# Kernel tuning notes

Measured on AMD Instinct MI355X. Metric: run time of the kernel, lower is better.

## Reference

```python
"""Hybrid decoder trunk: DEPTH layers of a Hymba-style parallel-head-group block
with a Conformer-style macaron FFN pair and memory cross-attention.

Per layer (pre-RMSNorm before every sub-layer, plain residual adds):
  x += 1/2 * SwiGLU_1(RMSNorm(x))
  h  = RMSNorm(x); z = h @ W_in   (one combined projection, columns split among head groups)
       group A (short gated conv, 8 channel groups x 64): y_A = B * causal_dwconv3(C * V)
       group B (forgetting attention, 8 heads x 64):     softmax(q k^T / sqrt(d) + c_t - c_s), c = cumsum log sigmoid(f)
       y = concat(RMSNorm(y_A), RMSNorm(y_B)) @ W_out
  x += y
  x += CrossAttn(RMSNorm(x), RMSNorm(mem))   (4 heads over 256 memory tokens)
  x += 1/2 * SwiGLU_2(RMSNorm(x))
Output: RMSNorm(x).

Inputs: x (BATCH, SEQ, D_MODEL), mem (BATCH, 256, D_MODEL), per-layer weights stacked on a
leading DEPTH axis. Output: (BATCH, SEQ, D_MODEL).
"""
import jax, jax.numpy as jnp
from jax import lax

D_MODEL = 1024
BATCH = 1
SEQ = 16384
DEPTH = 2

MIX_WIDTH = D_MODEL
CONV_WIDTH = MIX_WIDTH // 2
ATT_WIDTH = MIX_WIDTH - CONV_WIDTH
HEAD_DIM = 64
N_ATT_HEADS = ATT_WIDTH // HEAD_DIM
CONV_K = 3
N_MEM = 256
N_XHEADS = 4
XHEAD_DIM = D_MODEL // N_XHEADS
D_FF = 2816
Q_BLOCK = 128
EPS = 1e-6
IN_COLS = 3 * CONV_WIDTH + 3 * ATT_WIDTH + N_ATT_HEADS
SPLITS = [CONV_WIDTH, 2 * CONV_WIDTH, 3 * CONV_WIDTH,
          3 * CONV_WIDTH + ATT_WIDTH, 3 * CONV_WIDTH + 2 * ATT_WIDTH,
          3 * CONV_WIDTH + 3 * ATT_WIDTH]


def rmsnorm(x, g):
    xf = x.astype(jnp.float32)
    y = xf * lax.rsqrt(jnp.mean(xf * xf, axis=-1, keepdims=True) + EPS)
    return (y * g.astype(jnp.float32)).astype(x.dtype)


def swiglu(h, w_gu, w_down):
    gate, up = jnp.split(h @ w_gu, 2, axis=-1)
    return (jax.nn.silu(gate) * up) @ w_down


def causal_depthwise_conv(u, w):
    kern = w[:, None, :].astype(u.dtype)
    return lax.conv_general_dilated(
        u, kern, window_strides=(1,), padding=[(CONV_K - 1, 0)],
        dimension_numbers=('NWC', 'WIO', 'NWC'), feature_group_count=u.shape[-1])


def forgetting_attention(q, k, v, log_f):
    B, S, H, Dh = q.shape
    nb = S // Q_BLOCK
    scale = Dh ** -0.5
    c = jnp.cumsum(log_f, axis=1).transpose(0, 2, 1)
    qb = q.reshape(B, nb, Q_BLOCK, H, Dh).transpose(1, 0, 3, 2, 4)
    cqb = c.reshape(B, H, nb, Q_BLOCK).transpose(2, 0, 1, 3)
    kpos = jnp.arange(S)

    def block(args):
        i, q_i, cq_i = args
        s = jnp.einsum('bhqd,bkhd->bhqk', q_i, k,
                       preferred_element_type=jnp.float32) * scale
        s = s + cq_i[..., None] - c[:, :, None, :]
        qpos = i * Q_BLOCK + jnp.arange(Q_BLOCK)
        mask = kpos[None, :] <= qpos[:, None]
        s = jnp.where(mask, s, -jnp.inf)
        p = jax.nn.softmax(s, axis=-1)
        return jnp.einsum('bhqk,bkhd->bqhd', p.astype(v.dtype), v)

    out = lax.map(block, (jnp.arange(nb), qb, cqb))
    return out.transpose(1, 0, 2, 3, 4).reshape(B, S, H * Dh)


def memory_cross_attention(h, m, w_q, w_kv, w_o):
    B, S, _ = h.shape
    M = m.shape[1]
    q = (h @ w_q).reshape(B, S, N_XHEADS, XHEAD_DIM)
    k, v = jnp.split(m @ w_kv, 2, axis=-1)
    k = k.reshape(B, M, N_XHEADS, XHEAD_DIM)
    v = v.reshape(B, M, N_XHEADS, XHEAD_DIM)
    s = jnp.einsum('bshd,bmhd->bhsm', q, k,
                   preferred_element_type=jnp.float32) * (XHEAD_DIM ** -0.5)
    p = jax.nn.softmax(s, axis=-1)
    o = jnp.einsum('bhsm,bmhd->bshd', p.astype(v.dtype), v).reshape(B, S, D_MODEL)
    return o @ w_o


def setup_inputs(seed: int = 0) -> dict:
    key = jax.random.key(seed)
    ks = jax.random.split(key, 24)
    f32 = jnp.float32

    def w(k, shape, fan_in):
        return jax.random.normal(k, shape, f32) * (fan_in ** -0.5)

    def gain(k, shape):
        return 1.0 + 0.1 * jax.random.normal(k, shape, f32)

    return {
        "x": jax.random.normal(ks[0], (BATCH, SEQ, D_MODEL), f32),
        "mem": jax.random.normal(ks[1], (BATCH, N_MEM, D_MODEL), f32),
        "g_ffn1": gain(ks[2], (DEPTH, D_MODEL)),
        "w_ffn1_gu": w(ks[3], (DEPTH, D_MODEL, 2 * D_FF), D_MODEL),
        "w_ffn1_down": w(ks[4], (DEPTH, D_FF, D_MODEL), D_FF),
        "g_mix": gain(ks[5], (DEPTH, D_MODEL)),
        "w_mix_in": w(ks[6], (DEPTH, D_MODEL, IN_COLS), D_MODEL),
        "w_conv": w(ks[7], (DEPTH, CONV_K, CONV_WIDTH), CONV_K),
        "b_f": 2.0 + 0.5 * jax.random.normal(ks[8], (DEPTH, N_ATT_HEADS), f32),
        "g_conv_out": gain(ks[9], (DEPTH, CONV_WIDTH)),
        "g_att_out": gain(ks[10], (DEPTH, ATT_WIDTH)),
        "w_mix_out": w(ks[11], (DEPTH, MIX_WIDTH, D_MODEL), MIX_WIDTH),
        "g_xattn": gain(ks[12], (DEPTH, D_MODEL)),
        "g_mem": gain(ks[13], (DEPTH, D_MODEL)),
        "w_xq": w(ks[14], (DEPTH, D_MODEL, D_MODEL), D_MODEL),
        "w_xkv": w(ks[15], (DEPTH, D_MODEL, 2 * D_MODEL), D_MODEL),
        "w_xo": w(ks[16], (DEPTH, D_MODEL, D_MODEL), D_MODEL),
        "g_ffn2": gain(ks[17], (DEPTH, D_MODEL)),
        "w_ffn2_gu": w(ks[18], (DEPTH, D_MODEL, 2 * D_FF), D_MODEL),
        "w_ffn2_down": w(ks[19], (DEPTH, D_FF, D_MODEL), D_FF),
        "g_final": gain(ks[20], (D_MODEL,)),
    }


def reference(x, mem, g_ffn1, w_ffn1_gu, w_ffn1_down, g_mix, w_mix_in, w_conv, b_f,
              g_conv_out, g_att_out, w_mix_out, g_xattn, g_mem, w_xq, w_xkv, w_xo,
              g_ffn2, w_ffn2_gu, w_ffn2_down, g_final):
    B, S, _ = x.shape
    for l in range(DEPTH):
        x = x + 0.5 * swiglu(rmsnorm(x, g_ffn1[l]), w_ffn1_gu[l], w_ffn1_down[l])

        h = rmsnorm(x, g_mix[l])
        z = h @ w_mix_in[l]
        zb, zc, zv, zq, zk, zval, zf = jnp.split(z, SPLITS, axis=-1)

        y_conv = zb * causal_depthwise_conv(zc * zv, w_conv[l])

        log_f = jax.nn.log_sigmoid((zf + b_f[l]).astype(jnp.float32))
        q = zq.reshape(B, S, N_ATT_HEADS, HEAD_DIM)
        k = zk.reshape(B, S, N_ATT_HEADS, HEAD_DIM)
        v = zval.reshape(B, S, N_ATT_HEADS, HEAD_DIM)
        y_att = forgetting_attention(q, k, v, log_f)

        y = jnp.concatenate([rmsnorm(y_conv, g_conv_out[l]),
                             rmsnorm(y_att, g_att_out[l])], axis=-1)
        x = x + y @ w_mix_out[l]

        x = x + memory_cross_attention(rmsnorm(x, g_xattn[l]), rmsnorm(mem, g_mem[l]),
                                       w_xq[l], w_xkv[l], w_xo[l])

        x = x + 0.5 * swiglu(rmsnorm(x, g_ffn2[l]), w_ffn2_gu[l], w_ffn2_down[l])
    return rmsnorm(x, g_final)
```

## Files before the change

### kernel.hip

```cpp
#include <hip/hip_runtime.h>
#include <hip/hip_cooperative_groups.h>
#include <cstdio>
#include <cstdint>
#include <cmath>
typedef unsigned wt_u32x4 __attribute__((ext_vector_type(4)));
__device__ __forceinline__ void store16_wt(void* p, wt_u32x4 v) { asm volatile("global_store_dwordx4 %0, %1, off sc1\n\ts_nop 1" :: "v"(p), "v"(v) : "memory"); }
__device__ __forceinline__ float lane_get(float v, int src_lane) { return __builtin_bit_cast(float, __builtin_amdgcn_ds_bpermute(src_lane << 2, __builtin_bit_cast(int, v))); }
namespace pg8 {
#define PG8_LAS __attribute__((address_space(3)))
typedef unsigned short bf16_t;
typedef short bf16x8 __attribute__((ext_vector_type(8)));
typedef float f32x4 __attribute__((ext_vector_type(4)));
typedef unsigned u32x4 __attribute__((ext_vector_type(4)));
constexpr int BM = 256, BK = 64, HALF = 128, HTB = HALF * BK * 2  , STAGE_BYTES = 8 * HTB, NXCD = 8, WGM = 8;

__host__ __device__ __forceinline__ int lds_byte(int r, int c) { const int st = (r >> 4) * 2 + (c >> 5), rr = r & 15, cc = c & 31, ob = rr * 64 + cc * 2; return st * 1024 + (ob ^ (((ob >> 9) & 1) << 5)); }
__host__ __device__ __forceinline__ void stage_rc(int b, int& R, int& C) { const int st = b / 1024, sb = b % 1024, swz = sb ^ (((sb >> 9) & 1) << 5); R = (st >> 1) * 16 + swz / 64; C = (st & 1) * 32 + (swz % 64) / 2; }
__host__ __device__ __forceinline__ int perm32(int rho) { const int n = rho >> 4, i = rho & 15; return 8 * (i >> 2) + 4 * n + (i & 3); }

struct Unit { int pm, pn; };
struct Gemm { const bf16_t* A; const bf16_t* Bt; int M, N, K; int lda, ldb; long a_pn, b_pn; };

struct StaticOrder {
    int nM, nN, nwg, G, c;
// ... 497 lines not shown
  for(;t+5<NT;t+=2){
    STEP(pB0,pB1,pA0,pA1,t,true,true,true);     WAIT_BAR(2); RESC(); ROT();
    STEP(pA0,pA1,pB0,pB1,t+1,true,true,true);   WAIT_BAR(2); RESC(); ROT();
  }
  #undef CMASK
  #define CMASK(P0,P1,t) do{int jb_=(t)-(NT-4); if(jb_>=0)cmask(P0,P1,jb_,qrel,hi);}while(0)
  #define ENDW(tt) do{ if((tt)+3<NT){WAIT_BAR(2);} else if((tt)+2<NT){WAIT_BAR(1);} else {WAIT_BAR(0);} }while(0)
  for(;t+1<NT;t+=2){
    STEP(pB0,pB1,pA0,pA1,t,(t+3<NT),(t+1<NT),(t+1<NT));       ENDW(t);   RESC(); ROT();
    STEP(pA0,pA1,pB0,pB1,t+1,(t+4<NT),(t+2<NT),(t+2<NT));     ENDW(t+1); RESC(); ROT();
  }
  STEP(pB0,pB1,pA0,pA1,NT-1,false,false,false); RESC();
  { float sacc=pB0[0]+pB0[1]; _Pragma("unroll") for(int r=2;r<16;++r)sacc+=pB0[r]; _Pragma("unroll") for(int r=0;r<16;++r)sacc+=pB1[r]; l_reg+=sacc;
    pw0=(u32x4){PKW(pB0,0),PKW(pB0,2),PKW(pB0,4),PKW(pB0,6)};pw1=(u32x4){PKW(pB0,8),PKW(pB0,10),PKW(pB0,12),PKW(pB0,14)};pw2=(u32x4){PKW(pB1,0),PKW(pB1,2),PKW(pB1,4),PKW(pB1,6)};pw3=(u32x4){PKW(pB1,8),PKW(pB1,10),PKW(pB1,12),PKW(pB1,14)};
    SBAR(); pv(o,(int)(unsigned)(uintptr_t)vp0+sl_cur,PAF(0),PAF(1),PAF(2),PAF(3)); }
  #undef PKW
  #undef PAF
  #undef VFR
  #undef PIN
  #undef MX3
  #undef GAPA
  #undef GAPB
  #undef EX
  #undef VRD
  #undef KRD
  #undef STEP
  #undef ENDW
  {auto rr=__builtin_amdgcn_permlane32_swap(__float_as_uint(l_reg),__float_as_uint(l_reg),false,false);l_reg=__uint_as_float(rr[0])+__uint_as_float(rr[1]);}
  if(hi==0)wsf[32+r32]=l_reg;asm volatile("s_waitcnt lgkmcnt(0)":::"memory");
  float rli[16];
  #pragma unroll
  for(int r=0;r<16;++r)rli[r]=__builtin_amdgcn_rcpf(wsf[32+crow(r,hi)]);
  bf16*Ow=O+(rowbase+q0+wid*QBLK)*(long)odm+h*D;
  { bf16*stg=(bf16*)(shm+LDS_OST)+wid*2048;
    #pragma unroll
    for(int r=0;r<16;++r){const int orow=crow(r,hi);
      #pragma unroll
      for(int d0=0;d0<2;++d0)stg[orow*64+d0*32+r32]=__float2bfloat16(o[d0][r]*rli[r]);}
    asm volatile("s_waitcnt lgkmcnt(0)":::"memory");
    #pragma unroll
    for(int i=0;i<4;++i){const int row=i*8+(lane>>3),ch=lane&7; const u32x4 v=*(const u32x4*)(stg+row*64+ch*8); ATTN_STORE16(Ow+(long)row*odm+ch*8,v);} }
  asm volatile("s_waitcnt lgkmcnt(0)\n\ts_barrier":::"memory");
  #undef DMA_K
  #undef DMA_V
  #undef CMASK
  #undef LOADB
  #undef LOADB1
  #undef START
  #undef RESC
  #undef ROT
}
constexpr int ATTN_LDS_BYTES=LDS_BYTES;
struct AttnTensors { const bf16* Q; const bf16* K; const bf16* V; bf16* O; const float* cl; const float* ctot; const float* kpart; int odm; };
template<int THRL> __device__ __forceinline__ void attn_phase(char*lds,const AttnTensors&T,int G,int vcu,int tid){
  constexpr int NP=NHEAD*NQB/2;
  for(int L=vcu;L<2*NP;L+=G){ const int p=L%NP, s=p%(NQB/2), qb=(L<NP)?(NQB-1-s):s, h=(L<NP)?p/(NQB/2):((p/(NQB/2)+NHEAD/2)%NHEAD);
    attn_unit<THRL>(0,h,qb,T.Q,T.K,T.V,T.O,T.cl+(long)h*SEQ,T.ctot+(long)h*(SEQ/64),T.kpart,lds,tid,T.odm); }
}
#undef SBAR
#undef WAIT_BAR
}

namespace cg = cooperative_groups;
#define LAS __attribute__((address_space(3)))
typedef unsigned short bfr;
typedef unsigned v4u __attribute__((ext_vector_type(4)));
typedef float f32x4 __attribute__((ext_vector_type(4)));
constexpr int M = 16384, D = 1024, FF = 2816, NGU = 2 * FF, ZP = 3072, INC = 3080, NMEM = 256, NH = 8, CW = 512, DEPTH = 2;
constexpr float EPS = 1e-6f, LOG2E = 1.4426950408889634f;
constexpr size_t KiB = 1024, MiB = 1u << 20;
constexpr size_t WS_MEMN = 0, WS_KMEM = 512 * KiB, WS_VT = 1024 * KiB, WS_MEMKV_L = 1 * MiB;
constexpr size_t WS_CL = 3 * MiB, WS_CTOT = 3 * MiB + 512 * KiB, WS_WF = 3 * MiB + 768 * KiB, WS_KPART = 3 * MiB + 576 * KiB, WS_BAR = 3 * MiB + 640 * KiB, WS_PCNT = 3 * MiB + 656 * KiB,     WS_STATS = 4 * MiB;
constexpr size_t WS_W = 8 * MiB, W_LAYER = 49 * MiB;
constexpr size_t OFF_GU1 = 0, OFF_D1 = 11 * MiB, OFF_MI = 16 * MiB + 512 * KiB, OFF_MO = 22 * MiB + 512 * KiB, OFF_XQ = 24 * MiB + 512 * KiB, OFF_XKV = 26 * MiB + 512 * KiB,
                 OFF_XO = 30 * MiB + 512 * KiB, OFF_GU2 = 32 * MiB + 512 * KiB, OFF_D2 = 43 * MiB + 512 * KiB;
static_assert(OFF_D2 + (size_t)D * FF * 2 == W_LAYER && OFF_D1 == (size_t)NGU * D * 2, "weight map");
constexpr size_t WS_XB = 106 * MiB, WS_BIG = 138 * MiB, WS_END = 234 * MiB;
constexpr int RSTD_OFF = 139264;
constexpr int LDS_MISC = 155648 - 64;
constexpr int LDS_BYTES = 155648;
static_assert(attn_body::LDS_BYTES <= LDS_MISC && pg8::STAGE_BYTES <= LDS_MISC, "LDS map");
static_assert(attn_body::LDS_BYTES <= LDS_BYTES && pg8::STAGE_BYTES <= LDS_BYTES, "LDS map");

__device__ __forceinline__ float wave_sum(float v, int lane) {
#pragma unroll
    for (int o = 1; o < 64; o <<= 1) v += lane_get(v, lane ^ o);
    return v;
}
__device__ __forceinline__ unsigned f2bf(float f) { unsigned u = __builtin_bit_cast(unsigned, f); return (u + 0x7fffu + ((u >> 16) & 1u)) >> 16; }
__device__ __forceinline__ unsigned pk2(float lo, float hi) { return f2bf(lo) | (f2bf(hi) << 16); }
__device__ __forceinline__ float bf_lo(unsigned u) { return __builtin_bit_cast(float, u << 16); }
__device__ __forceinline__ float bf_hi(unsigned u) { return __builtin_bit_cast(float, u & 0xffff0000u); }

constexpr int TR_SCR_BYTES = 17408;
__device__ __forceinline__ void p0_transpose_item(const float* W, int srcN, int K, int ndst, bfr* WT, LAS float* scr, int item, int lane, const float* g, int mode, float wsc = 1.0f) {
    const int nblk = ndst / 64, kb = item / nblk, nb = item % nblk, k0 = 64 * kb, n0 = 64 * nb;
    int sc = n0; if (mode == 1) { const int tile = n0 >> 8, loc = n0 & 255; sc = (loc < 128) ? (tile * 128 + loc) : (FF + tile * 128 + loc - 128); }
    const float* src = W + (size_t)k0 * srcN + sc + lane;
    float v[64];
#pragma unroll
    for (int kk = 0; kk < 64; ++kk) v[kk] = src[(size_t)kk * srcN];
    if (g) {
#pragma unroll
        for (int kk = 0; kk < 64; ++kk) v[kk] *= g[k0 + kk] * wsc; }
    else if (wsc != 1.0f) {
#pragma unroll
        for (int kk = 0; kk < 64; ++kk) v[kk] *= wsc; }
#pragma unroll
    for (int kk = 0; kk < 64; ++kk) scr[kk * 65 + lane] = v[kk];
// ... 250 lines not shown
    if (threadIdx.x < 16) ((LAS unsigned*)(lds + LDS_MISC))[threadIdx.x] = 0u;
    __syncthreads();
    XcdBarrier xbar; xbar.bar = nullptr; xbar.x = 0; xbar.st = nullptr;
    if (hi - lo > 1) xbar = xcd_barrier_post((unsigned*)(a.ws + WS_BAR), (volatile LAS unsigned*)(lds + LDS_MISC));
    if (hi < 0) cg::this_grid().sync();
#define PH_BEGIN if (ph >= lo && ph < hi) { int tid = threadIdx.x, zz_ = 0; asm volatile("" : "+v"(tid), "+v"(zz_)); \
    unsigned char* const ws = opaque_p(a.ws, zz_); float* const out = opaque_p(a.out, zz_); const int G = opaque_s((int)gridDim.x, zz_), bx = opaque_s((int)blockIdx.x, zz_); \
    const int lane = tid & 63, wave = __builtin_amdgcn_readfirstlane(tid >> 6), vcu = (G % 8 == 0) ? (bx % 8) * (G / 8) + bx / 8 : bx, gw = bx * 8 + wave, NGW = G * 8; \
    (void)lane; (void)vcu; (void)gw; (void)NGW; \
    bfr* const xb = (bfr*)(ws + WS_XB); bfr* const big = (bfr*)(ws + WS_BIG); bfr* const memn = (bfr*)(ws + WS_MEMN); \
    bfr* const act = big; bfr* const z = big; bfr* const qx = big; bfr* const Pb = big + (size_t)M * D; bfr* const ox = big + 2 * (size_t)M * D; \
    float* const cl = (float*)(ws + WS_CL); float* const ctot = (float*)(ws + WS_CTOT); float* const stats = (float*)(ws + WS_STATS); (void)stats; \
    const unsigned char* const wl = ws + WS_W + (size_t)l * W_LAYER; bfr* const kmem = (bfr*)(ws + WS_KMEM + (size_t)l * WS_MEMKV_L); bfr* const vt = (bfr*)(ws + WS_VT + (size_t)l * WS_MEMKV_L); \
    (void)xb; (void)memn; (void)act; (void)z; (void)qx; (void)Pb; (void)ox; (void)cl; (void)ctot; (void)wl; (void)kmem; (void)vt;
#define PH_END   if (ph + 1 < hi) xcd_barrier(xbar); } ++ph;
    using pg8::Gemm; using pg8::StaticOrder; using pg8::gemm_phase;

    { const int l = 0; PH_BEGIN { In in;
#pragma unroll
        for (int i = 0; i < 21; ++i) in.p[i] = a.in[i];
        prologue_phase(in, out, ws, lds, gw, NGW, wave, lane); } PH_END }

    { constexpr int l = 0; constexpr int f = 0;
            PH_BEGIN {
                const Gemm g{xb, (const bfr*)(wl + (f ? OFF_GU2 : OFF_GU1)), M, NGU, D, D, D, 0, 256L * D}; StaticOrder S; S.init(M, NGU, G, bx);
                const pg8::EpiSwiglu E{act, FF, (const LAS float*)(lds + RSTD_OFF)}; pg8::fill_rstd_table((LAS float*)(lds + RSTD_OFF), stats, S, tid);
                if (f == 0 && bx == 0 && tid < 16) ((float*)(ws + WS_KPART))[tid] = 0.f;
                gemm_phase<pg8::EpiSwiglu, StaticOrder, true, true>(lds, g, S, E, tid);
                { In in;
#pragma unroll
                    for (int i = 0; i < 21; ++i) in.p[i] = a.in[i];
                    convert_in_idle_slot<1 + 2 * l + f>(in, ws, lds, bx, G, wave, lane); __syncthreads(); }
                if (f == 0) {
                    const Gemm gk{memn, (const bfr*)(wl + OFF_XKV), NMEM, D, D, D, D, 0, 256L * D}; StaticOrder Sk; Sk.init(NMEM, D, G, (bx + G - 128 % G) % G);
                    const pg8::EpiScaleBf16 Ek{kmem, D, 1.f, 0, 0, 1.f, nullptr, true};
                    gemm_phase<pg8::EpiScaleBf16, StaticOrder, true, true>(lds, gk, Sk, Ek, tid);
                    const Gemm gv{(const bfr*)(wl + OFF_XKV) + (size_t)D * D, memn, D, NMEM, D, D, D, 0, 256L * D}; StaticOrder Sv; Sv.init(D, NMEM, G, (bx + G - 132 % G) % G);
                    const pg8::EpiScaleBf16 Ev{vt, NMEM, 1.f, 0, 0, 1.f, nullptr, true};
                    gemm_phase<pg8::EpiScaleBf16, StaticOrder, true, true>(lds, gv, Sv, Ev, tid);
                } } PH_END
            PH_BEGIN {
                const Gemm g{act, (const bfr*)(wl + (f ? OFF_D2 : OFF_D1)), M, D, FF, FF, FF, 0, 256L * FF}; StaticOrder S; S.init(M, D, G, bx);
                const pg8::EpiResid E{xb, D, stats};
                gemm_phase<pg8::EpiResid, StaticOrder, true, true>(lds, g, S, E, tid); } PH_END
            if (f == 0) {
                PH_BEGIN {
                    const Gemm g{xb, (const bfr*)(wl + OFF_MI), M, ZP, D, D, D, 0, 256L * D}; StaticOrder S; S.init(M, ZP, G, bx);
                    const pg8::EpiMixIn E{z, ZP, attn_body::C2, (float*)(ws + WS_KPART), (const LAS float*)(lds + RSTD_OFF)}; pg8::fill_rstd_table((LAS float*)(lds + RSTD_OFF), stats, S, tid);
                    gemm_phase<pg8::EpiMixIn, StaticOrder, true, true>(lds, g, S, E, tid);
                    fgate_phase(xb, (const float*)(ws + WS_WF) + (size_t)l * NH * D, a.in[8] + l * NH, cl, ctot, (LAS float*)lds, bx, G, tid, lane, wave);
                    } PH_END
                PH_BEGIN {
                    const attn_body::AttnTensors AT{(const attn_body::bf16*)(z + 3 * CW), (const attn_body::bf16*)(z + 4 * CW), (const attn_body::bf16*)(z + 5 * CW), (attn_body::bf16*)(z + 3 * CW), cl, ctot, (const float*)(ws + WS_KPART), ZP};
                    attn_body::attn_phase<32>((char*)lds_raw, AT, G, vcu, tid);
                    } PH_END
                PH_BEGIN {
                    const Gemm g{z + 4 * CW, (const bfr*)(wl + OFF_MO), M, D, D, ZP, D, 0, 256L * D}; StaticOrder S; S.init(M, D, G, bx);
                    { pg8::Unit u0; if (S.next(0, u0)) { const int pb = (u0.pm * 256 + u0.pn * 64) / 2;
                        mixnorm_phase(z, a.in[7] + (size_t)l * 3 * CW, a.in[9] + l * CW, a.in[10] + l * CW, pb + wave, pb + 32, 8, lane);
                        panel_sync((unsigned*)(ws + WS_PCNT) + (2 * l + 0) * 4096 + 64 * u0.pm); } }
                    const pg8::EpiResid E{xb, D, stats};
                    gemm_phase<pg8::EpiResid, StaticOrder, true, true>(lds, g, S, E, tid); } PH_END
                PH_BEGIN {
                    const Gemm g{xb, (const bfr*)(wl + OFF_XQ), M, D, D, D, D, 0, 256L * D}; StaticOrder S; S.init(M, D, G, bx);
                    const pg8::EpiScaleBf16 E{qx, D, 0.0625f * LOG2E, 0, 0, 1.f, stats, false};
                    gemm_phase<pg8::EpiScaleBf16, StaticOrder, true, true>(lds, g, S, E, tid);
                    asm volatile("s_waitcnt vmcnt(0)" ::: "memory"); __builtin_amdgcn_fence(__ATOMIC_RELEASE, "workgroup"); __syncthreads(); __builtin_amdgcn_fence(__ATOMIC_ACQUIRE, "workgroup");
                    const Gemm gs{qx, kmem, M, D, 256, D, D, 256, 256};
                    const pg8::EpiSoftmax Es{Pb, D};
                    gemm_phase<pg8::EpiSoftmax, StaticOrder, false, true>(lds, gs, S, Es, tid);
                    asm volatile("s_waitcnt vmcnt(0)" ::: "memory"); __builtin_amdgcn_fence(__ATOMIC_RELEASE, "workgroup"); __syncthreads(); __builtin_amdgcn_fence(__ATOMIC_ACQUIRE, "workgroup");
                    const Gemm go{Pb, vt, M, D, 256, D, 256, 256, 256L * 256};
                    const pg8::EpiScaleBf16 Eo{ox, D, 1.f, 0, 0, 1.f, nullptr, true};
                    gemm_phase<pg8::EpiScaleBf16, StaticOrder, true, true>(lds, go, S, Eo, tid);
                    { pg8::Unit u0; if (S.next(0, u0)) panel_sync((unsigned*)(ws + WS_PCNT) + (2 * l + 1) * 4096 + 64 * u0.pm); }
                    const Gemm gx{ox, (const bfr*)(wl + OFF_XO), M, D, D, D, D, 0, 256L * D};
                    const pg8::EpiResid Ex{xb, D, stats};
                    gemm_phase<pg8::EpiResid, StaticOrder, true, true>(lds, gx, S, Ex, tid); } PH_END
            }
    }
    { constexpr int l = 0; constexpr int f = 1;
            PH_BEGIN {
                const Gemm g{xb, (const bfr*)(wl + (f ? OFF_GU2 : OFF_GU1)), M, NGU, D, D, D, 0, 256L * D}; StaticOrder S; S.init(M, NGU, G, bx);
                const pg8::EpiSwiglu E{act, FF, (const LAS float*)(lds + RSTD_OFF)}; pg8::fill_rstd_table((LAS float*)(lds + RSTD_OFF), stats, S, tid);
                if (f == 0 && bx == 0 && tid < 16) ((float*)(ws + WS_KPART))[tid] = 0.f;
                gemm_phase<pg8::EpiSwiglu, StaticOrder, true, true>(lds, g, S, E, tid);
                { In in;
#pragma unroll
                    for (int i = 0; i < 21; ++i) in.p[i] = a.in[i];
                    convert_in_idle_slot<1 + 2 * l + f>(in, ws, lds, bx, G, wave, lane); __syncthreads(); }
                if (f == 0) {
                    const Gemm gk{memn, (const bfr*)(wl + OFF_XKV), NMEM, D, D, D, D, 0, 256L * D}; StaticOrder Sk; Sk.init(NMEM, D, G, (bx + G - 128 % G) % G);
                    const pg8::EpiScaleBf16 Ek{kmem, D, 1.f, 0, 0, 1.f, nullptr, true};
                    gemm_phase<pg8::EpiScaleBf16, StaticOrder, true, true>(lds, gk, Sk, Ek, tid);
                    const Gemm gv{(const bfr*)(wl + OFF_XKV) + (size_t)D * D, memn, D, NMEM, D, D, D, 0, 256L * D}; StaticOrder Sv; Sv.init(D, NMEM, G, (bx + G - 132 % G) % G);
                    const pg8::EpiScaleBf16 Ev{vt, NMEM, 1.f, 0, 0, 1.f, nullptr, true};
                    gemm_phase<pg8::EpiScaleBf16, StaticOrder, true, true>(lds, gv, Sv, Ev, tid);
                } } PH_END
            PH_BEGIN {
                const Gemm g{act, (const bfr*)(wl + (f ? OFF_D2 : OFF_D1)), M, D, FF, FF, FF, 0, 256L * FF}; StaticOrder S; S.init(M, D, G, bx);
                const pg8::EpiResid E{xb, D, stats};
                gemm_phase<pg8::EpiResid, StaticOrder, true, true>(lds, g, S, E, tid); } PH_END
            if (f == 0) {
                PH_BEGIN {
                    const Gemm g{xb, (const bfr*)(wl + OFF_MI), M, ZP, D, D, D, 0, 256L * D}; StaticOrder S; S.init(M, ZP, G, bx);
                    const pg8::EpiMixIn E{z, ZP, attn_body::C2, (float*)(ws + WS_KPART), (const LAS float*)(lds + RSTD_OFF)}; pg8::fill_rstd_table((LAS float*)(lds + RSTD_OFF), stats, S, tid);
                    gemm_phase<pg8::EpiMixIn, StaticOrder, true, true>(lds, g, S, E, tid);
                    fgate_phase(xb, (const float*)(ws + WS_WF) + (size_t)l * NH * D, a.in[8] + l * NH, cl, ctot, (LAS float*)lds, bx, G, tid, lane, wave);
                    } PH_END
                PH_BEGIN {
                    const attn_body::AttnTensors AT{(const attn_body::bf16*)(z + 3 * CW), (const attn_body::bf16*)(z + 4 * CW), (const attn_body::bf16*)(z + 5 * CW), (attn_body::bf16*)(z + 3 * CW), cl, ctot, (const float*)(ws + WS_KPART), ZP};
                    attn_body::attn_phase<32>((char*)lds_raw, AT, G, vcu, tid);
                    } PH_END
                PH_BEGIN {
                    const Gemm g{z + 4 * CW, (const bfr*)(wl + OFF_MO), M, D, D, ZP, D, 0, 256L * D}; StaticOrder S; S.init(M, D, G, bx);
                    { pg8::Unit u0; if (S.next(0, u0)) { const int pb = (u0.pm * 256 + u0.pn * 64) / 2;
                        mixnorm_phase(z, a.in[7] + (size_t)l * 3 * CW, a.in[9] + l * CW, a.in[10] + l * CW, pb + wave, pb + 32, 8, lane);
                        panel_sync((unsigned*)(ws + WS_PCNT) + (2 * l + 0) * 4096 + 64 * u0.pm); } }
                    const pg8::EpiResid E{xb, D, stats};
                    gemm_phase<pg8::EpiResid, StaticOrder, true, true>(lds, g, S, E, tid); } PH_END
                PH_BEGIN {
                    const Gemm g{xb, (const bfr*)(wl + OFF_XQ), M, D, D, D, D, 0, 256L * D}; StaticOrder S; S.init(M, D, G, bx);
                    const pg8::EpiScaleBf16 E{qx, D, 0.0625f * LOG2E, 0, 0, 1.f, stats, false};
                    gemm_phase<pg8::EpiScaleBf16, StaticOrder, true, true>(lds, g, S, E, tid);
                    asm volatile("s_waitcnt vmcnt(0)" ::: "memory"); __builtin_amdgcn_fence(__ATOMIC_RELEASE, "workgroup"); __syncthreads(); __builtin_amdgcn_fence(__ATOMIC_ACQUIRE, "workgroup");
                    const Gemm gs{qx, kmem, M, D, 256, D, D, 256, 256};
                    const pg8::EpiSoftmax Es{Pb, D};
                    gemm_phase<pg8::EpiSoftmax, StaticOrder, false, true>(lds, gs, S, Es, tid);
                    asm volatile("s_waitcnt vmcnt(0)" ::: "memory"); __builtin_amdgcn_fence(__ATOMIC_RELEASE, "workgroup"); __syncthreads(); __builtin_amdgcn_fence(__ATOMIC_ACQUIRE, "workgroup");
                    const Gemm go{Pb, vt, M, D, 256, D, 256, 256, 256L * 256};
                    const pg8::EpiScaleBf16 Eo{ox, D, 1.f, 0, 0, 1.f, nullptr, true};
                    gemm_phase<pg8::EpiScaleBf16, StaticOrder, true, true>(lds, go, S, Eo, tid);
                    { pg8::Unit u0; if (S.next(0, u0)) panel_sync((unsigned*)(ws + WS_PCNT) + (2 * l + 1) * 4096 + 64 * u0.pm); }
                    const Gemm gx{ox, (const bfr*)(wl + OFF_XO), M, D, D, D, D, 0, 256L * D};
                    const pg8::EpiResid Ex{xb, D, stats};
                    gemm_phase<pg8::EpiResid, StaticOrder, true, true>(lds, gx, S, Ex, tid); } PH_END
            }
    }
    { constexpr int l = 1; constexpr int f = 0;
            PH_BEGIN {
                const Gemm g{xb, (const bfr*)(wl + (f ? OFF_GU2 : OFF_GU1)), M, NGU, D, D, D, 0, 256L * D}; StaticOrder S; S.init(M, NGU, G, bx);
                const pg8::EpiSwiglu E{act, FF, (const LAS float*)(lds + RSTD_OFF)}; pg8::fill_rstd_table((LAS float*)(lds + RSTD_OFF), stats, S, tid);
                if (f == 0 && bx == 0 && tid < 16) ((float*)(ws + WS_KPART))[tid] = 0.f;
                gemm_phase<pg8::EpiSwiglu, StaticOrder, true, true>(lds, g, S, E, tid);
                { In in;
#pragma unroll
                    for (int i = 0; i < 21; ++i) in.p[i] = a.in[i];
                    convert_in_idle_slot<1 + 2 * l + f>(in, ws, lds, bx, G, wave, lane); __syncthreads(); }
                if (f == 0) {
                    const Gemm gk{memn, (const bfr*)(wl + OFF_XKV), NMEM, D, D, D, D, 0, 256L * D}; StaticOrder Sk; Sk.init(NMEM, D, G, (bx + G - 128 % G) % G);
                    const pg8::EpiScaleBf16 Ek{kmem, D, 1.f, 0, 0, 1.f, nullptr, true};
                    gemm_phase<pg8::EpiScaleBf16, StaticOrder, true, true>(lds, gk, Sk, Ek, tid);
                    const Gemm gv{(const bfr*)(wl + OFF_XKV) + (size_t)D * D, memn, D, NMEM, D, D, D, 0, 256L * D}; StaticOrder Sv; Sv.init(D, NMEM, G, (bx + G - 132 % G) % G);
                    const pg8::EpiScaleBf16 Ev{vt, NMEM, 1.f, 0, 0, 1.f, nullptr, true};
                    gemm_phase<pg8::EpiScaleBf16, StaticOrder, true, true>(lds, gv, Sv, Ev, tid);
                } } PH_END
            PH_BEGIN {
                const Gemm g{act, (const bfr*)(wl + (f ? OFF_D2 : OFF_D1)), M, D, FF, FF, FF, 0, 256L * FF}; StaticOrder S; S.init(M, D, G, bx);
                const pg8::EpiResid E{xb, D, stats};
                gemm_phase<pg8::EpiResid, StaticOrder, true, true>(lds, g, S, E, tid); } PH_END
            if (f == 0) {
                PH_BEGIN {
                    const Gemm g{xb, (const bfr*)(wl + OFF_MI), M, ZP, D, D, D, 0, 256L * D}; StaticOrder S; S.init(M, ZP, G, bx);
                    const pg8::EpiMixIn E{z, ZP, attn_body::C2, (float*)(ws + WS_KPART), (const LAS float*)(lds + RSTD_OFF)}; pg8::fill_rstd_table((LAS float*)(lds + RSTD_OFF), stats, S, tid);
                    gemm_phase<pg8::EpiMixIn, StaticOrder, true, true>(lds, g, S, E, tid);
                    fgate_phase(xb, (const float*)(ws + WS_WF) + (size_t)l * NH * D, a.in[8] + l * NH, cl, ctot, (LAS float*)lds, bx, G, tid, lane, wave);
                    } PH_END
                PH_BEGIN {
                    const attn_body::AttnTensors AT{(const attn_body::bf16*)(z + 3 * CW), (const attn_body::bf16*)(z + 4 * CW), (const attn_body::bf16*)(z + 5 * CW), (attn_body::bf16*)(z + 3 * CW), cl, ctot, (const float*)(ws + WS_KPART), ZP};
                    attn_body::attn_phase<32>((char*)lds_raw, AT, G, vcu, tid);
                    } PH_END
                PH_BEGIN {
                    const Gemm g{z + 4 * CW, (const bfr*)(wl + OFF_MO), M, D, D, ZP, D, 0, 256L * D}; StaticOrder S; S.init(M, D, G, bx);
                    { pg8::Unit u0; if (S.next(0, u0)) { const int pb = (u0.pm * 256 + u0.pn * 64) / 2;
                        mixnorm_phase(z, a.in[7] + (size_t)l * 3 * CW, a.in[9] + l * CW, a.in[10] + l * CW, pb + wave, pb + 32, 8, lane);
                        panel_sync((unsigned*)(ws + WS_PCNT) + (2 * l + 0) * 4096 + 64 * u0.pm); } }
                    const pg8::EpiResid E{xb, D, stats};
                    gemm_phase<pg8::EpiResid, StaticOrder, true, true>(lds, g, S, E, tid); } PH_END
                PH_BEGIN {
                    const Gemm g{xb, (const bfr*)(wl + OFF_XQ), M, D, D, D, D, 0, 256L * D}; StaticOrder S; S.init(M, D, G, bx);
                    const pg8::EpiScaleBf16 E{qx, D, 0.0625f * LOG2E, 0, 0, 1.f, stats, false};
                    gemm_phase<pg8::EpiScaleBf16, StaticOrder, true, true>(lds, g, S, E, tid);
                    asm volatile("s_waitcnt vmcnt(0)" ::: "memory"); __builtin_amdgcn_fence(__ATOMIC_RELEASE, "workgroup"); __syncthreads(); __builtin_amdgcn_fence(__ATOMIC_ACQUIRE, "workgroup");
                    const Gemm gs{qx, kmem, M, D, 256, D, D, 256, 256};
                    const pg8::EpiSoftmax Es{Pb, D};
                    gemm_phase<pg8::EpiSoftmax, StaticOrder, false, true>(lds, gs, S, Es, tid);
                    asm volatile("s_waitcnt vmcnt(0)" ::: "memory"); __builtin_amdgcn_fence(__ATOMIC_RELEASE, "workgroup"); __syncthreads(); __builtin_amdgcn_fence(__ATOMIC_ACQUIRE, "workgroup");
                    const Gemm go{Pb, vt, M, D, 256, D, 256, 256, 256L * 256};
                    const pg8::EpiScaleBf16 Eo{ox, D, 1.f, 0, 0, 1.f, nullptr, true};
                    gemm_phase<pg8::EpiScaleBf16, StaticOrder, true, true>(lds, go, S, Eo, tid);
                    { pg8::Unit u0; if (S.next(0, u0)) panel_sync((unsigned*)(ws + WS_PCNT) + (2 * l + 1) * 4096 + 64 * u0.pm); }
                    const Gemm gx{ox, (const bfr*)(wl + OFF_XO), M, D, D, D, D, 0, 256L * D};
                    const pg8::EpiResid Ex{xb, D, stats};
                    gemm_phase<pg8::EpiResid, StaticOrder, true, true>(lds, gx, S, Ex, tid); } PH_END
            }
    }
    { constexpr int l = 1; constexpr int f = 1;
            PH_BEGIN {
                const Gemm g{xb, (const bfr*)(wl + (f ? OFF_GU2 : OFF_GU1)), M, NGU, D, D, D, 0, 256L * D}; StaticOrder S; S.init(M, NGU, G, bx);
                const pg8::EpiSwiglu E{act, FF, (const LAS float*)(lds + RSTD_OFF)}; pg8::fill_rstd_table((LAS float*)(lds + RSTD_OFF), stats, S, tid);
                if (f == 0 && bx == 0 && tid < 16) ((float*)(ws + WS_KPART))[tid] = 0.f;
                gemm_phase<pg8::EpiSwiglu, StaticOrder, true, true>(lds, g, S, E, tid);
                { In in;
#pragma unroll
                    for (int i = 0; i < 21; ++i) in.p[i] = a.in[i];
                    convert_in_idle_slot<1 + 2 * l + f>(in, ws, lds, bx, G, wave, lane); __syncthreads(); }
                if (f == 0) {
                    const Gemm gk{memn, (const bfr*)(wl + OFF_XKV), NMEM, D, D, D, D, 0, 256L * D}; StaticOrder Sk; Sk.init(NMEM, D, G, (bx + G - 128 % G) % G);
                    const pg8::EpiScaleBf16 Ek{kmem, D, 1.f, 0, 0, 1.f, nullptr, true};
                    gemm_phase<pg8::EpiScaleBf16, StaticOrder, true, true>(lds, gk, Sk, Ek, tid);
                    const Gemm gv{(const bfr*)(wl + OFF_XKV) + (size_t)D * D, memn, D, NMEM, D, D, D, 0, 256L * D}; StaticOrder Sv; Sv.init(D, NMEM, G, (bx + G - 132 % G) % G);
                    const pg8::EpiScaleBf16 Ev{vt, NMEM, 1.f, 0, 0, 1.f, nullptr, true};
                    gemm_phase<pg8::EpiScaleBf16, StaticOrder, true, true>(lds, gv, Sv, Ev, tid);
                } } PH_END
            PH_BEGIN {
                const Gemm g{act, (const bfr*)(wl + (f ? OFF_D2 : OFF_D1)), M, D, FF, FF, FF, 0, 256L * FF}; StaticOrder S; S.init(M, D, G, bx);
                const pg8::EpiResid E{xb, D, stats};
                gemm_phase<pg8::EpiResid, StaticOrder, true, true>(lds, g, S, E, tid); } PH_END
            if (f == 0) {
                PH_BEGIN {
                    const Gemm g{xb, (const bfr*)(wl + OFF_MI), M, ZP, D, D, D, 0, 256L * D}; StaticOrder S; S.init(M, ZP, G, bx);
                    const pg8::EpiMixIn E{z, ZP, attn_body::C2, (float*)(ws + WS_KPART), (const LAS float*)(lds + RSTD_OFF)}; pg8::fill_rstd_table((LAS float*)(lds + RSTD_OFF), stats, S, tid);
                    gemm_phase<pg8::EpiMixIn, StaticOrder, true, true>(lds, g, S, E, tid);
                    fgate_phase(xb, (const float*)(ws + WS_WF) + (size_t)l * NH * D, a.in[8] + l * NH, cl, ctot, (LAS float*)lds, bx, G, tid, lane, wave);
                    } PH_END
                PH_BEGIN {
                    const attn_body::AttnTensors AT{(const attn_body::bf16*)(z + 3 * CW), (const attn_body::bf16*)(z + 4 * CW), (const attn_body::bf16*)(z + 5 * CW), (attn_body::bf16*)(z + 3 * CW), cl, ctot, (const float*)(ws + WS_KPART), ZP};
                    attn_body::attn_phase<32>((char*)lds_raw, AT, G, vcu, tid);
                    } PH_END
                PH_BEGIN {
                    const Gemm g{z + 4 * CW, (const bfr*)(wl + OFF_MO), M, D, D, ZP, D, 0, 256L * D}; StaticOrder S; S.init(M, D, G, bx);
                    { pg8::Unit u0; if (S.next(0, u0)) { const int pb = (u0.pm * 256 + u0.pn * 64) / 2;
                        mixnorm_phase(z, a.in[7] + (size_t)l * 3 * CW, a.in[9] + l * CW, a.in[10] + l * CW, pb + wave, pb + 32, 8, lane);
                        panel_sync((unsigned*)(ws + WS_PCNT) + (2 * l + 0) * 4096 + 64 * u0.pm); } }
                    const pg8::EpiResid E{xb, D, stats};
                    gemm_phase<pg8::EpiResid, StaticOrder, true, true>(lds, g, S, E, tid); } PH_END
                PH_BEGIN {
                    const Gemm g{xb, (const bfr*)(wl + OFF_XQ), M, D, D, D, D, 0, 256L * D}; StaticOrder S; S.init(M, D, G, bx);
                    const pg8::EpiScaleBf16 E{qx, D, 0.0625f * LOG2E, 0, 0, 1.f, stats, false};
                    gemm_phase<pg8::EpiScaleBf16, StaticOrder, true, true>(lds, g, S, E, tid);
                    asm volatile("s_waitcnt vmcnt(0)" ::: "memory"); __builtin_amdgcn_fence(__ATOMIC_RELEASE, "workgroup"); __syncthreads(); __builtin_amdgcn_fence(__ATOMIC_ACQUIRE, "workgroup");
                    const Gemm gs{qx, kmem, M, D, 256, D, D, 256, 256};
                    const pg8::EpiSoftmax Es{Pb, D};
                    gemm_phase<pg8::EpiSoftmax, StaticOrder, false, true>(lds, gs, S, Es, tid);
                    asm volatile("s_waitcnt vmcnt(0)" ::: "memory"); __builtin_amdgcn_fence(__ATOMIC_RELEASE, "workgroup"); __syncthreads(); __builtin_amdgcn_fence(__ATOMIC_ACQUIRE, "workgroup");
                    const Gemm go{Pb, vt, M, D, 256, D, 256, 256, 256L * 256};
                    const pg8::EpiScaleBf16 Eo{ox, D, 1.f, 0, 0, 1.f, nullptr, true};
                    gemm_phase<pg8::EpiScaleBf16, StaticOrder, true, true>(lds, go, S, Eo, tid);
                    { pg8::Unit u0; if (S.next(0, u0)) panel_sync((unsigned*)(ws + WS_PCNT) + (2 * l + 1) * 4096 + 64 * u0.pm); }
                    const Gemm gx{ox, (const bfr*)(wl + OFF_XO), M, D, D, D, D, 0, 256L * D};
                    const pg8::EpiResid Ex{xb, D, stats};
                    gemm_phase<pg8::EpiResid, StaticOrder, true, true>(lds, gx, S, Ex, tid); } PH_END
            }
    }
    { const int l = 0; PH_BEGIN final_phase(xb, out, a.in[20], gw, NGW, lane); PH_END }
#undef PH_BEGIN
#undef PH_END
}

extern "C" void kernel_launch(void* const* d_in, const int* in_sizes, int n_in, void* d_out, int out_size, void* d_ws, size_t ws_size, hipStream_t stream) {
    static int grid = 0;
    if (grid == 0) {
        if (n_in != 21 || out_size != M * D || ws_size < WS_END) { fprintf(stderr, "kernel_launch: unexpected problem (n_in %d, out %d, ws %zu)\n", n_in, out_size, ws_size); grid = -1; return; }
        int dev = 0, cus = 0, per_cu = 0;
        hipGetDevice(&dev); hipDeviceGetAttribute(&cus, hipDeviceAttributeMultiprocessorCount, dev);
        if (hipFuncSetAttribute((const void*)mk_fwd, hipFuncAttributeMaxDynamicSharedMemorySize, LDS_BYTES) != hipSuccess) { fprintf(stderr, "kernel_launch: hipFuncSetAttribute(%d B LDS) failed\n", LDS_BYTES); }
        if (hipOccupancyMaxActiveBlocksPerMultiprocessor(&per_cu, (const void*)mk_fwd, 512, LDS_BYTES) != hipSuccess || per_cu < 1) { fprintf(stderr, "kernel_launch: occupancy query says %d\n", per_cu); per_cu = 1; }
        (void)hipGetLastError();
        grid = cus;
        if (grid != 256) fprintf(stderr, "kernel_launch: %d CUs; built for 256\n", grid);
    }
    if (grid < 0) return;
    Args a{};
    for (int i = 0; i < 21; ++i) a.in[i] = (const float*)d_in[i];
    a.out = (float*)d_out; a.ws = (unsigned char*)d_ws;
#if MK_ONE_LAUNCH
    a.ph_lo = 0; a.ph_hi = NPH;
    if (hipMemsetAsync((char*)d_ws + WS_BAR, 0, 80 * KiB, stream) != hipSuccess) { fprintf(stderr, "kernel_launch: memset of the barrier words failed\n"); return; }
    void* args[] = {&a};
    hipError_t e = hipLaunchCooperativeKernel((const void*)mk_fwd, dim3(grid), dim3(512), args, LDS_BYTES, stream);
    if (e != hipSuccess) fprintf(stderr, "kernel_launch: cooperative launch failed: %s (grid %d)\n", hipGetErrorString(e), grid);
#else
    for (int p = 0; p < NPH; ++p) { a.ph_lo = p; a.ph_hi = p + 1; hipLaunchKernelGGL(mk_fwd, dim3(grid), dim3(512), LDS_BYTES, stream, a); }
#endif
}
```

Baseline: 1.704 ms.

## Pair attention heads by forget-bias rank to balance work across CUs

When the grid has 256 workgroups, each group of 32 workgroups gets a fixed pair of attention heads. The pair is chosen by ranking the forget-gate biases at runtime, so the head with the k-th smallest bias is paired with the k-th largest. Heads with stronger decay presumably skip more key blocks, so the intent is to even out per-workgroup load and cut tail imbalance in the attention phase. The workgroup-scoped release/acquire fences between the cross-attention sub-GEMMs are also replaced by a single-thread agent-scope acquire between two barriers. That changes the memory-ordering guarantees and adds an extra barrier.

```diff
diff --git a/kernel.hip b/kernel.hip
--- a/kernel.hip
+++ b/kernel.hip
@@ -573,9 +573,9 @@
 }
 constexpr int ATTN_LDS_BYTES=LDS_BYTES;
 struct AttnTensors { const bf16* Q; const bf16* K; const bf16* V; bf16* O; const float* cl; const float* ctot; const float* kpart; int odm; };
-template<int THRL> __device__ __forceinline__ void attn_phase(char*lds,const AttnTensors&T,int G,int vcu,int tid){
+template<int THRL> __device__ __forceinline__ void attn_phase(char*lds,const AttnTensors&T,int G,int vcu,int tid,int hA,int hB){
   constexpr int NP=NHEAD*NQB/2;
-  for(int L=vcu;L<2*NP;L+=G){ const int p=L%NP, s=p%(NQB/2), qb=(L<NP)?(NQB-1-s):s, h=(L<NP)?p/(NQB/2):((p/(NQB/2)+NHEAD/2)%NHEAD);
+  for(int L=vcu;L<2*NP;L+=G){ const int p=L%NP, s=p%(NQB/2), qb=(L<NP)?(NQB-1-s):s, h=(hA>=0)?((L<NP)?hA:hB):((L<NP)?p/(NQB/2):((p/(NQB/2)+NHEAD/2)%NHEAD));
     attn_unit<THRL>(0,h,qb,T.Q,T.K,T.V,T.O,T.cl+(long)h*SEQ,T.ctot+(long)h*(SEQ/64),T.kpart,lds,tid,T.odm); }
 }
 #undef SBAR
@@ -932,7 +932,17 @@
                     } PH_END
                 PH_BEGIN {
                     const attn_body::AttnTensors AT{(const attn_body::bf16*)(z + 3 * CW), (const attn_body::bf16*)(z + 4 * CW), (const attn_body::bf16*)(z + 5 * CW), (attn_body::bf16*)(z + 3 * CW), cl, ctot, (const float*)(ws + WS_KPART), ZP};
-                    attn_body::attn_phase<32>((char*)lds_raw, AT, G, vcu, tid);
+                    int hA = -1, hB = -1;
+                    if (G == 256) { const int hs = vcu >> 5; float bv[NH];
+#pragma unroll
+                        for (int j = 0; j < NH; ++j) bv[j] = __builtin_bit_cast(float, __builtin_amdgcn_readfirstlane(__builtin_bit_cast(int, a.in[8][l * NH + j])));
+#pragma unroll
+                        for (int j = 0; j < NH; ++j) { int rank = 0;
+#pragma unroll
+                            for (int k = 0; k < NH; ++k) rank += ((bv[k] < bv[j]) || (bv[k] == bv[j] && k < j)) ? 1 : 0;
+                            if (rank == hs) hA = j; if (rank == NH - 1 - hs) hB = j; }
+                        hA = __builtin_amdgcn_readfirstlane(hA); hB = __builtin_amdgcn_readfirstlane(hB); }
+                    attn_body::attn_phase<32>((char*)lds_raw, AT, G, vcu, tid, hA, hB);
                     } PH_END
                 PH_BEGIN {
                     const Gemm g{z + 4 * CW, (const bfr*)(wl + OFF_MO), M, D, D, ZP, D, 0, 256L * D}; StaticOrder S; S.init(M, D, G, bx);
@@ -945,11 +955,11 @@
                     const Gemm g{xb, (const bfr*)(wl + OFF_XQ), M, D, D, D, D, 0, 256L * D}; StaticOrder S; S.init(M, D, G, bx);
                     const pg8::EpiScaleBf16 E{qx, D, 0.0625f * LOG2E, 0, 0, 1.f, stats, false};
                     gemm_phase<pg8::EpiScaleBf16, StaticOrder, true, true>(lds, g, S, E, tid);
-                    asm volatile("s_waitcnt vmcnt(0)" ::: "memory"); __builtin_amdgcn_fence(__ATOMIC_RELEASE, "workgroup"); __syncthreads(); __builtin_amdgcn_fence(__ATOMIC_ACQUIRE, "workgroup");
+                    asm volatile("s_waitcnt vmcnt(0)" ::: "memory"); __syncthreads(); if (tid == 0) { __builtin_amdgcn_fence(__ATOMIC_ACQUIRE, "agent"); asm volatile("s_waitcnt vmcnt(0)" ::: "memory"); } __syncthreads();
                     const Gemm gs{qx, kmem, M, D, 256, D, D, 256, 256};
                     const pg8::EpiSoftmax Es{Pb, D};
                     gemm_phase<pg8::EpiSoftmax, StaticOrder, false, true>(lds, gs, S, Es, tid);
-                    asm volatile("s_waitcnt vmcnt(0)" ::: "memory"); __builtin_amdgcn_fence(__ATOMIC_RELEASE, "workgroup"); __syncthreads(); __builtin_amdgcn_fence(__ATOMIC_ACQUIRE, "workgroup");
+                    asm volatile("s_waitcnt vmcnt(0)" ::: "memory"); __syncthreads(); if (tid == 0) { __builtin_amdgcn_fence(__ATOMIC_ACQUIRE, "agent"); asm volatile("s_waitcnt vmcnt(0)" ::: "memory"); } __syncthreads();
                     const Gemm go{Pb, vt, M, D, 256, D, 256, 256, 256L * 256};
                     const pg8::EpiScaleBf16 Eo{ox, D, 1.f, 0, 0, 1.f, nullptr, true};
                     gemm_phase<pg8::EpiScaleBf16, StaticOrder, true, true>(lds, go, S, Eo, tid);
@@ -990,7 +1000,17 @@
                     } PH_END
                 PH_BEGIN {
                     const attn_body::AttnTensors AT{(const attn_body::bf16*)(z + 3 * CW), (const attn_body::bf16*)(z + 4 * CW), (const attn_body::bf16*)(z + 5 * CW), (attn_body::bf16*)(z + 3 * CW), cl, ctot, (const float*)(ws + WS_KPART), ZP};
-                    attn_body::attn_phase<32>((char*)lds_raw, AT, G, vcu, tid);
+                    int hA = -1, hB = -1;
+                    if (G == 256) { const int hs = vcu >> 5; float bv[NH];
+#pragma unroll
+                        for (int j = 0; j < NH; ++j) bv[j] = __builtin_bit_cast(float, __builtin_amdgcn_readfirstlane(__builtin_bit_cast(int, a.in[8][l * NH + j])));
+#pragma unroll
+                        for (int j = 0; j < NH; ++j) { int rank = 0;
+#pragma unroll
+                            for (int k = 0; k < NH; ++k) rank += ((bv[k] < bv[j]) || (bv[k] == bv[j] && k < j)) ? 1 : 0;
+                            if (rank == hs) hA = j; if (rank == NH - 1 - hs) hB = j; }
+                        hA = __builtin_amdgcn_readfirstlane(hA); hB = __builtin_amdgcn_readfirstlane(hB); }
+                    attn_body::attn_phase<32>((char*)lds_raw, AT, G, vcu, tid, hA, hB);
                     } PH_END
                 PH_BEGIN {
                     const Gemm g{z + 4 * CW, (const bfr*)(wl + OFF_MO), M, D, D, ZP, D, 0, 256L * D}; StaticOrder S; S.init(M, D, G, bx);
@@ -1003,11 +1023,11 @@
                     const Gemm g{xb, (const bfr*)(wl + OFF_XQ), M, D, D, D, D, 0, 256L * D}; StaticOrder S; S.init(M, D, G, bx);
                     const pg8::EpiScaleBf16 E{qx, D, 0.0625f * LOG2E, 0, 0, 1.f, stats, false};
                     gemm_phase<pg8::EpiScaleBf16, StaticOrder, true, true>(lds, g, S, E, tid);
-                    asm volatile("s_waitcnt vmcnt(0)" ::: "memory"); __builtin_amdgcn_fence(__ATOMIC_RELEASE, "workgroup"); __syncthreads(); __builtin_amdgcn_fence(__ATOMIC_ACQUIRE, "workgroup");
+                    asm volatile("s_waitcnt vmcnt(0)" ::: "memory"); __syncthreads(); if (tid == 0) { __builtin_amdgcn_fence(__ATOMIC_ACQUIRE, "agent"); asm volatile("s_waitcnt vmcnt(0)" ::: "memory"); } __syncthreads();
                     const Gemm gs{qx, kmem, M, D, 256, D, D, 256, 256};
                     const pg8::EpiSoftmax Es{Pb, D};
                     gemm_phase<pg8::EpiSoftmax, StaticOrder, false, true>(lds, gs, S, Es, tid);
-                    asm volatile("s_waitcnt vmcnt(0)" ::: "memory"); __builtin_amdgcn_fence(__ATOMIC_RELEASE, "workgroup"); __syncthreads(); __builtin_amdgcn_fence(__ATOMIC_ACQUIRE, "workgroup");
+                    asm volatile("s_waitcnt vmcnt(0)" ::: "memory"); __syncthreads(); if (tid == 0) { __builtin_amdgcn_fence(__ATOMIC_ACQUIRE, "agent"); asm volatile("s_waitcnt vmcnt(0)" ::: "memory"); } __syncthreads();
                     const Gemm go{Pb, vt, M, D, 256, D, 256, 256, 256L * 256};
                     const pg8::EpiScaleBf16 Eo{ox, D, 1.f, 0, 0, 1.f, nullptr, true};
                     gemm_phase<pg8::EpiScaleBf16, StaticOrder, true, true>(lds, go, S, Eo, tid);
@@ -1048,7 +1068,17 @@
                     } PH_END
                 PH_BEGIN {
                     const attn_body::AttnTensors AT{(const attn_body::bf16*)(z + 3 * CW), (const attn_body::bf16*)(z + 4 * CW), (const attn_body::bf16*)(z + 5 * CW), (attn_body::bf16*)(z + 3 * CW), cl, ctot, (const float*)(ws + WS_KPART), ZP};
-                    attn_body::attn_phase<32>((char*)lds_raw, AT, G, vcu, tid);
+                    int hA = -1, hB = -1;
+                    if (G == 256) { const int hs = vcu >> 5; float bv[NH];
+#pragma unroll
+                        for (int j = 0; j < NH; ++j) bv[j] = __builtin_bit_cast(float, __builtin_amdgcn_readfirstlane(__builtin_bit_cast(int, a.in[8][l * NH + j])));
+#pragma unroll
+                        for (int j = 0; j < NH; ++j) { int rank = 0;
+#pragma unroll
+                            for (int k = 0; k < NH; ++k) rank += ((bv[k] < bv[j]) || (bv[k] == bv[j] && k < j)) ? 1 : 0;
+                            if (rank == hs) hA = j; if (rank == NH - 1 - hs) hB = j; }
+                        hA = __builtin_amdgcn_readfirstlane(hA); hB = __builtin_amdgcn_readfirstlane(hB); }
+                    attn_body::attn_phase<32>((char*)lds_raw, AT, G, vcu, tid, hA, hB);
                     } PH_END
                 PH_BEGIN {
                     const Gemm g{z + 4 * CW, (const bfr*)(wl + OFF_MO), M, D, D, ZP, D, 0, 256L * D}; StaticOrder S; S.init(M, D, G, bx);
@@ -1061,11 +1091,11 @@
                     const Gemm g{xb, (const bfr*)(wl + OFF_XQ), M, D, D, D, D, 0, 256L * D}; StaticOrder S; S.init(M, D, G, bx);
                     const pg8::EpiScaleBf16 E{qx, D, 0.0625f * LOG2E, 0, 0, 1.f, stats, false};
                     gemm_phase<pg8::EpiScaleBf16, StaticOrder, true, true>(lds, g, S, E, tid);
-                    asm volatile("s_waitcnt vmcnt(0)" ::: "memory"); __builtin_amdgcn_fence(__ATOMIC_RELEASE, "workgroup"); __syncthreads(); __builtin_amdgcn_fence(__ATOMIC_ACQUIRE, "workgroup");
+                    asm volatile("s_waitcnt vmcnt(0)" ::: "memory"); __syncthreads(); if (tid == 0) { __builtin_amdgcn_fence(__ATOMIC_ACQUIRE, "agent"); asm volatile("s_waitcnt vmcnt(0)" ::: "memory"); } __syncthreads();
                     const Gemm gs{qx, kmem, M, D, 256, D, D, 256, 256};
                     const pg8::EpiSoftmax Es{Pb, D};
                     gemm_phase<pg8::EpiSoftmax, StaticOrder, false, true>(lds, gs, S, Es, tid);
-                    asm volatile("s_waitcnt vmcnt(0)" ::: "memory"); __builtin_amdgcn_fence(__ATOMIC_RELEASE, "workgroup"); __syncthreads(); __builtin_amdgcn_fence(__ATOMIC_ACQUIRE, "workgroup");
+                    asm volatile("s_waitcnt vmcnt(0)" ::: "memory"); __syncthreads(); if (tid == 0) { __builtin_amdgcn_fence(__ATOMIC_ACQUIRE, "agent"); asm volatile("s_waitcnt vmcnt(0)" ::: "memory"); } __syncthreads();
                     const Gemm go{Pb, vt, M, D, 256, D, 256, 256, 256L * 256};
                     const pg8::EpiScaleBf16 Eo{ox, D, 1.f, 0, 0, 1.f, nullptr, true};
                     gemm_phase<pg8::EpiScaleBf16, StaticOrder, true, true>(lds, go, S, Eo, tid);
@@ -1106,7 +1136,17 @@
                     } PH_END
                 PH_BEGIN {
                     const attn_body::AttnTensors AT{(const attn_body::bf16*)(z + 3 * CW), (const attn_body::bf16*)(z + 4 * CW), (const attn_body::bf16*)(z + 5 * CW), (attn_body::bf16*)(z + 3 * CW), cl, ctot, (const float*)(ws + WS_KPART), ZP};
-                    attn_body::attn_phase<32>((char*)lds_raw, AT, G, vcu, tid);
+                    int hA = -1, hB = -1;
+                    if (G == 256) { const int hs = vcu >> 5; float bv[NH];
+#pragma unroll
+                        for (int j = 0; j < NH; ++j) bv[j] = __builtin_bit_cast(float, __builtin_amdgcn_readfirstlane(__builtin_bit_cast(int, a.in[8][l * NH + j])));
+#pragma unroll
+                        for (int j = 0; j < NH; ++j) { int rank = 0;
+#pragma unroll
+                            for (int k = 0; k < NH; ++k) rank += ((bv[k] < bv[j]) || (bv[k] == bv[j] && k < j)) ? 1 : 0;
+                            if (rank == hs) hA = j; if (rank == NH - 1 - hs) hB = j; }
+                        hA = __builtin_amdgcn_readfirstlane(hA); hB = __builtin_amdgcn_readfirstlane(hB); }
+                    attn_body::attn_phase<32>((char*)lds_raw, AT, G, vcu, tid, hA, hB);
                     } PH_END
                 PH_BEGIN {
                     const Gemm g{z + 4 * CW, (const bfr*)(wl + OFF_MO), M, D, D, ZP, D, 0, 256L * D}; StaticOrder S; S.init(M, D, G, bx);
@@ -1119,11 +1159,11 @@
                     const Gemm g{xb, (const bfr*)(wl + OFF_XQ), M, D, D, D, D, 0, 256L * D}; StaticOrder S; S.init(M, D, G, bx);
                     const pg8::EpiScaleBf16 E{qx, D, 0.0625f * LOG2E, 0, 0, 1.f, stats, false};
                     gemm_phase<pg8::EpiScaleBf16, StaticOrder, true, true>(lds, g, S, E, tid);
-                    asm volatile("s_waitcnt vmcnt(0)" ::: "memory"); __builtin_amdgcn_fence(__ATOMIC_RELEASE, "workgroup"); __syncthreads(); __builtin_amdgcn_fence(__ATOMIC_ACQUIRE, "workgroup");
+                    asm volatile("s_waitcnt vmcnt(0)" ::: "memory"); __syncthreads(); if (tid == 0) { __builtin_amdgcn_fence(__ATOMIC_ACQUIRE, "agent"); asm volatile("s_waitcnt vmcnt(0)" ::: "memory"); } __syncthreads();
                     const Gemm gs{qx, kmem, M, D, 256, D, D, 256, 256};
                     const pg8::EpiSoftmax Es{Pb, D};
                     gemm_phase<pg8::EpiSoftmax, StaticOrder, false, true>(lds, gs, S, Es, tid);
-                    asm volatile("s_waitcnt vmcnt(0)" ::: "memory"); __builtin_amdgcn_fence(__ATOMIC_RELEASE, "workgroup"); __syncthreads(); __builtin_amdgcn_fence(__ATOMIC_ACQUIRE, "workgroup");
+                    asm volatile("s_waitcnt vmcnt(0)" ::: "memory"); __syncthreads(); if (tid == 0) { __builtin_amdgcn_fence(__ATOMIC_ACQUIRE, "agent"); asm volatile("s_waitcnt vmcnt(0)" ::: "memory"); } __syncthreads();
                     const Gemm go{Pb, vt, M, D, 256, D, 256, 256, 256L * 256};
                     const pg8::EpiScaleBf16 Eo{ox, D, 1.f, 0, 0, 1.f, nullptr, true};
                     gemm_phase<pg8::EpiScaleBf16, StaticOrder, true, true>(lds, go, S, Eo, tid);
```

Result: no change. 1.699 ms (-0.3%).
